# Kernel tuning notes

Measured on AMD Instinct MI355X. Metric: run time of the kernel, lower is better.

The kernel has to match this reference:

```python
import jax
import jax.numpy as jnp
from jax import lax

D_MODEL = 1024
BATCH = 8
SEQ = 4096
DEPTH = 4

GRID_W = 64
CTX_LEN = 256
N_MOD = 9
D_FF = 2816
DEEPNORM_ALPHA = (2.0 * DEPTH) ** 0.25
DEEPNORM_BETA = (8.0 * DEPTH) ** -0.25
LN_EPS = 1e-6

GLA_HEADS = 4
GLA_DK = 32
GLA_DV = 64
GLA_GATE_RANK = 16
GLA_GATE_TAU = 16.0
GLA_CHUNK = 64
GLA_W = GLA_HEADS * GLA_DV

SWA_Q_HEADS = 8
SWA_KV_HEADS = 2
SWA_HEAD_DIM = 64
SWA_WINDOW = 128
SWA_BLOCK = 128
SWA_W = SWA_Q_HEADS * SWA_HEAD_DIM
ROPE_BASE = 10000.0

RWKV_HEADS = 4
RWKV_N = 64
RWKV_DECAY_RANK = 64
RWKV_A_RANK = 64
RWKV_GATE_RANK = 128
RWKV_GN_EPS = 64e-5
RWKV_W = RWKV_HEADS * RWKV_N
RWKV_SIZES = (RWKV_W, RWKV_W, RWKV_W, RWKV_DECAY_RANK, RWKV_DECAY_RANK,
              RWKV_A_RANK, RWKV_A_RANK, RWKV_GATE_RANK)
RWKV_IN = 3 * RWKV_W + 2 * RWKV_DECAY_RANK + 2 * RWKV_A_RANK + RWKV_GATE_RANK

IN_SIZES = (GLA_HEADS * GLA_DK, GLA_HEADS * GLA_DK, GLA_W, GLA_W, GLA_GATE_RANK, GLA_GATE_RANK,
            SWA_W, SWA_KV_HEADS * SWA_HEAD_DIM, SWA_KV_HEADS * SWA_HEAD_DIM, RWKV_IN)
D_IN = (2 * GLA_HEADS * GLA_DK + 2 * GLA_W + 2 * GLA_GATE_RANK
        + SWA_W + 2 * SWA_KV_HEADS * SWA_HEAD_DIM + RWKV_IN)
D_MIX = GLA_W + SWA_W + RWKV_W


def split_cols(t, sizes):
    parts, start = [], 0
    for s in sizes:
        parts.append(t[..., start:start + s])
        start += s
    return parts


def flip(t):
    return t[:, ::-1]


def layer_norm(x, g, b):
    xf = x.astype(jnp.float32)
    mu = jnp.mean(xf, axis=-1, keepdims=True)
    var = jnp.mean(jnp.square(xf - mu), axis=-1, keepdims=True)
    y = (xf - mu) * lax.rsqrt(var + LN_EPS) * g.astype(jnp.float32) + b.astype(jnp.float32)
    return y.astype(x.dtype)


def post_norm(x, h, g, b):
    return layer_norm(DEEPNORM_ALPHA * x + h, g, b)


def adaln_params(cvec, w, b):
    m = jax.nn.silu(cvec) @ w + b
    return m.reshape(cvec.shape[0], 1, N_MOD, D_MODEL)


def modulate(h, m, i):
    return h * (1.0 + m[:, :, 3 * i + 1]) + m[:, :, 3 * i]


def swiglu(u, wg, wu, wd):
    return (jax.nn.silu(u @ wg) * (u @ wu)) @ wd


def half_ffn(h, m, i, wg, wu, wd, g, b):
    u = modulate(h, m, i)
    return post_norm(h, 0.5 * m[:, :, 3 * i + 2] * swiglu(u, wg, wu, wd), g, b)


def centred_shift(f):
    zero = jnp.zeros_like(f[:, :1])
    prev = jnp.concatenate([zero, f[:, :-1]], axis=1)
    nxt = jnp.concatenate([f[:, 1:], zero], axis=1)
    return 0.5 * (prev + nxt)


def axial_rope(t, row, col):
    half = t.shape[-1] // 2
    quarter = half // 2
    inv_freq = ROPE_BASE ** (-jnp.arange(quarter, dtype=jnp.float32) / quarter)

    def rotate(seg, pos):
        ang = pos.astype(jnp.float32)[:, None] * inv_freq
        cos = jnp.cos(ang)[None, :, None, :]
        sin = jnp.sin(ang)[None, :, None, :]
        s1 = seg[..., :quarter].astype(jnp.float32)
        s2 = seg[..., quarter:].astype(jnp.float32)
        return jnp.concatenate([s1 * cos - s2 * sin, s1 * sin + s2 * cos], axis=-1)

    out = jnp.concatenate([rotate(t[..., :half], row), rotate(t[..., half:], col)], axis=-1)
    return out.astype(t.dtype)


def sink_softmax(s, sink):
    sink = sink.astype(jnp.float32)
    m = jnp.maximum(jnp.max(s, axis=-1, keepdims=True), sink)
    p = jnp.exp(s - m)
    return p / (jnp.sum(p, axis=-1, keepdims=True) + jnp.exp(sink - m))


def bidirectional(scan_fn, fwd, bwd, s0_f, s0_b):
    y_f, s_f = scan_fn(*fwd, s0_f)
    y_b, s_b = scan_fn(*[flip(t) for t in bwd], s0_b)
    return y_f + flip(y_b), s_f, s_b


def gla_chunk_scan(q, k, v, log_g, s0):
    bsz, n, h, _ = q.shape
    dv = v.shape[-1]
    nc = n // GLA_CHUNK

    def chunks(t):
        t = t.astype(jnp.float32).reshape(bsz, nc, GLA_CHUNK, h, t.shape[-1])
        return jnp.moveaxis(t, 1, 0)

    pos = jnp.arange(GLA_CHUNK)
    lower = (pos[:, None] >= pos[None, :])[None, :, :, None, None]

    def step(S, inp):
        qc, kc, vc, gc = inp
        b = jnp.cumsum(gc, axis=1)
        rel = jnp.exp(jnp.where(lower, b[:, :, None] - b[:, None, :], -jnp.inf))
        att = jnp.einsum('bihd,bjhd,bijhd->bhij', qc, kc, rel)
        o = (jnp.einsum('bhij,bjhe->bihe', att, vc)
             + jnp.einsum('bihd,bhde->bihe', qc * jnp.exp(b), S))
        b_last = b[:, -1]
        S = (jnp.exp(b_last)[..., None] * S
             + jnp.einsum('bjhd,bjhe->bhde', kc * jnp.exp(b_last[:, None] - b), vc))
        return S, o

    S, o = lax.scan(step, s0, (chunks(q), chunks(k), chunks(v), chunks(log_g)))
    return jnp.moveaxis(o, 0, 1).reshape(bsz, n, h, dv), S


def gla_features(parts, gate_up, gate_bias):
    qa, ka, va, ga, zf, zb = parts
    bsz, n, _ = qa.shape
    q = qa.reshape(bsz, n, GLA_HEADS, GLA_DK) * (GLA_DK ** -0.5)
    k = ka.reshape(bsz, n, GLA_HEADS, GLA_DK)
    v = va.reshape(bsz, n, GLA_HEADS, GLA_DV)
    log_g = []
    for d, z in enumerate((zf, zb)):
        lg = jax.nn.log_sigmoid((z @ gate_up[d] + gate_bias[d]).astype(jnp.float32)) / GLA_GATE_TAU
        log_g.append(lg.reshape(bsz, n, GLA_HEADS, GLA_DK))
    return q, k, v, ga, log_g[0], log_g[1]


def gla_output(o, ga, norm_g):
    bsz, n = o.shape[:2]
    o = o * lax.rsqrt(jnp.mean(jnp.square(o), axis=-1, keepdims=True) + LN_EPS)
    o = o.reshape(bsz, n, GLA_W) * norm_g
    return (o * jax.nn.silu(ga)).astype(ga.dtype)


def swa_latent(q, k, v, k_ctx, v_ctx, sink):
    bsz, n, hq, hd = q.shape
    grp = hq // SWA_KV_HEADS
    nb = n // SWA_BLOCK
    scale = hd ** -0.5
    pad = ((0, 0), (SWA_BLOCK, SWA_BLOCK), (0, 0), (0, 0))
    kp, vp = jnp.pad(k, pad), jnp.pad(v, pad)
    qb = jnp.moveaxis(q.reshape(bsz, nb, SWA_BLOCK, SWA_KV_HEADS, grp, hd), 1, 0)
    sink_b = sink.reshape(SWA_KV_HEADS, grp)[None, :, :, None, None]

    def block(args):
        i, qi = args
        kb = lax.dynamic_slice_in_dim(kp, i * SWA_BLOCK, 3 * SWA_BLOCK, axis=1)
        vb = lax.dynamic_slice_in_dim(vp, i * SWA_BLOCK, 3 * SWA_BLOCK, axis=1)
        qpos = i * SWA_BLOCK + jnp.arange(SWA_BLOCK)
        kpos = (i - 1) * SWA_BLOCK + jnp.arange(3 * SWA_BLOCK)
        valid = ((jnp.abs(kpos[None, :] - qpos[:, None]) <= SWA_WINDOW)
                 & (kpos >= 0)[None, :] & (kpos < n)[None, :])
        s_loc = jnp.einsum('bqhgd,bkhd->bhgqk', qi, kb, preferred_element_type=jnp.float32) * scale
        s_loc = jnp.where(valid, s_loc, -jnp.inf)
        s_ctx = jnp.einsum('bqhgd,bkhd->bhgqk', qi, k_ctx, preferred_element_type=jnp.float32) * scale
        p = sink_softmax(jnp.concatenate([s_loc, s_ctx], axis=-1), sink_b).astype(v.dtype)
        return (jnp.einsum('bhgqk,bkhd->bqhgd', p[..., :3 * SWA_BLOCK], vb)
                + jnp.einsum('bhgqk,bkhd->bqhgd', p[..., 3 * SWA_BLOCK:], v_ctx))

    o = lax.map(block, (jnp.arange(nb), qb))
    return jnp.moveaxis(o, 0, 1).reshape(bsz, n, hq * hd)


def swa_context(q, k, v, sink):
    bsz, lc, hq, hd = q.shape
    grp = hq // SWA_KV_HEADS
    qg = q.reshape(bsz, lc, SWA_KV_HEADS, grp, hd)
    s = jnp.einsum('bqhgd,bkhd->bhgqk', qg, k, preferred_element_type=jnp.float32) * (hd ** -0.5)
    p = sink_softmax(s, sink.reshape(SWA_KV_HEADS, grp)[None, :, :, None, None]).astype(v.dtype)
    return jnp.einsum('bhgqk,bkhd->bqhgd', p, v).reshape(bsz, lc, hq * hd)


def rwkv7_scan(r, decay, k, v, kk, a, s0):
    def step(S, inp):
        r_t, w_t, k_t, v_t, kk_t, a_t = inp
        S = (S * w_t[:, :, None, :]
             - jnp.einsum('bhvk,bhk->bhv', S, kk_t)[..., None] * (kk_t * a_t)[:, :, None, :]
             + v_t[..., None] * k_t[:, :, None, :])
        return S, jnp.einsum('bhvk,bhk->bhv', S, r_t)

    xs = tuple(jnp.moveaxis(t.astype(jnp.float32), 1, 0) for t in (r, decay, k, v, kk, a))
    S, y = lax.scan(step, s0, xs)
    return jnp.moveaxis(y, 0, 1), S


def rwkv_features(f, mu, w0, w_up, a0, a_up, g_up, k_k, k_a):
    f = f + mu * (centred_shift(f) - f)
    r, k, v, zwf, zwb, zaf, zab, zg = split_cols(f, RWKV_SIZES)
    bsz, n, _ = f.shape

    def heads(t):
        return t.reshape(bsz, n, RWKV_HEADS, RWKV_N)

    kk = heads((k * k_k).astype(jnp.float32))
    kk = kk / jnp.maximum(jnp.sqrt(jnp.sum(jnp.square(kk), axis=-1, keepdims=True)), 1e-12)
    per_dir = []
    for d, (zw, za) in enumerate(((zwf, zaf), (zwb, zab))):
        w = -jax.nn.softplus(-(w0[d] + jnp.tanh(zw) @ w_up[d])) - 0.5
        decay = jnp.exp(-jnp.exp(w.astype(jnp.float32)))
        a = jax.nn.sigmoid(a0[d] + za @ a_up[d])
        k_d = k * (1.0 + (a - 1.0) * k_a)
        per_dir.append((heads(decay), heads(k_d), heads(a)))
    g = jax.nn.sigmoid(zg) @ g_up
    return heads(r), heads(v), kk, per_dir, g


def rwkv_mix(feats, s0_f, s0_b):
    r, v, kk, ((w_f, k_f, a_f), (w_b, k_b, a_b)), _ = feats
    return bidirectional(rwkv7_scan, (r, w_f, k_f, v, kk, a_f), (r, w_b, k_b, v, kk, a_b), s0_f, s0_b)


def rwkv_output(y, feats, r_k, gn_g, gn_b):
    r, v, _, ((_, k_f, _), (_, k_b, _)), g = feats
    bsz, n = y.shape[:2]
    mu = jnp.mean(y, axis=-1, keepdims=True)
    var = jnp.mean(jnp.square(y - mu), axis=-1, keepdims=True)
    yn = ((y - mu) * lax.rsqrt(var + RWKV_GN_EPS)).reshape(bsz, n, RWKV_W) * gn_g + gn_b
# ... rest of the reference not shown
```

## Files before the change

kernel.hip:

```cpp
#include <hip/hip_runtime.h>
#include <hip/hip_cooperative_groups.h>
#include <cstdio>
#include <cstdint>
namespace cg = cooperative_groups;
namespace pg8 {
#define PG8_LAS __attribute__((address_space(3)))
typedef unsigned short bf16_t;
typedef short bf16x8 __attribute__((ext_vector_type(8)));
typedef float f32x4 __attribute__((ext_vector_type(4)));
typedef unsigned u32x4 __attribute__((ext_vector_type(4)));
constexpr int BM = 256, BK = 64, HALF = 128, HTB = HALF * BK * 2  , STAGE_BYTES = 8 * HTB, NXCD = 8, WGM = 8;

__host__ __device__ __forceinline__ int lds_byte(int r, int c) { const int st = (r >> 4) * 2 + (c >> 5), rr = r & 15, cc = c & 31, ob = rr * 64 + cc * 2; return st * 1024 + (ob ^ (((ob >> 9) & 1) << 5)); }
__host__ __device__ __forceinline__ void stage_rc(int b, int& R, int& C) { const int st = b / 1024, sb = b % 1024, swz = sb ^ (((sb >> 9) & 1) << 5); R = (st >> 1) * 16 + swz / 64; C = (st & 1) * 32 + (swz % 64) / 2; }
__host__ __device__ __forceinline__ int perm32(int rho) { const int n = rho >> 4, i = rho & 15; return 8 * (i >> 2) + 4 * n + (i & 3); }

struct Unit { int pm, pn; };
struct Gemm { const bf16_t* A; const bf16_t* Bt; int M, N, K; };

struct StaticOrder {
    int nM, nN, nwg, G, c;
    __host__ __device__ void init(int M, int N, int G_, int c_) { nM = M / BM; nN = N / BM; nwg = nM * nN; G = G_; c = c_; }
    __host__ __device__ bool next(int i, Unit& u) const {
        const long L = (long)i * G + c; if (L >= nwg) return false;
// ... 21 lines not shown
#pragma unroll
            for (int m = 0; m < 4; ++m) {
                bf16_t* rowp = O + (size_t)(row0 + ai * HALF + m * 16) * ldc + col0;
                float h[8];
#pragma unroll
                for (int n = 0; n < 2; ++n)
#pragma unroll
                    for (int e = 0; e < 4; ++e) { const float g = acc[ai][0][m][n][e], up = acc[ai][1][m][n][e]; h[4 * n + e] = g * fast_sigmoid(g) * up; }
                u32x4 w; w.x = cvt_pk_bf16(h[0], h[1]); w.y = cvt_pk_bf16(h[2], h[3]); w.z = cvt_pk_bf16(h[4], h[5]); w.w = cvt_pk_bf16(h[6], h[7]);
                *(u32x4*)rowp = w;
            }
    }
};
struct EpiStore {
    static constexpr bool PERM = true, AFTER_DRAIN = false;
    bf16_t* O; int ldc;
    __device__ __forceinline__ void operator()(const f32x4 (&acc)[2][2][4][2], const Unit& u, int wr, int wc, int fr, int fq) const {
        const int row0 = u.pm * BM + wr * 64 + fr, col0 = u.pn * BM + wc * 32 + 8 * fq;
#pragma unroll
        for (int ai = 0; ai < 2; ++ai)
#pragma unroll
            for (int m = 0; m < 4; ++m) {
                bf16_t* rowp = O + (size_t)(row0 + ai * HALF + m * 16) * ldc + col0;
#pragma unroll
                for (int bj = 0; bj < 2; ++bj) { const f32x4 v0 = acc[ai][bj][m][0], v1 = acc[ai][bj][m][1];
                    u32x4 w; w.x = cvt_pk_bf16(v0[0], v0[1]); w.y = cvt_pk_bf16(v0[2], v0[3]); w.z = cvt_pk_bf16(v1[0], v1[1]); w.w = cvt_pk_bf16(v1[2], v1[3]);
                    *(u32x4*)(rowp + bj * HALF) = w; }
            }
    }
};
struct EpiResid {
    static constexpr bool PERM = false, AFTER_DRAIN = false;
    const float* src_lat; const float* src_ctx; float* dst_lat; float* dst_ctx; const float* gate  ; float alpha, coef;
    __device__ __forceinline__ void operator()(const f32x4 (&acc)[2][2][4][2], const Unit& u, int wr, int wc, int fr, int fq) const {
        const bool ctx = u.pm >= 128; const int bi = ctx ? 8 : (u.pm >> 4);
        const float* src = ctx ? src_ctx + (size_t)(u.pm - 128) * BM * 1024 : src_lat + (size_t)u.pm * BM * 1024;
        float* dst = ctx ? dst_ctx + (size_t)(u.pm - 128) * BM * 1024 : dst_lat + (size_t)u.pm * BM * 1024;
        const float* gp = gate + (size_t)bi * 9216;
        const int col0 = u.pn * BM + wc * 32 + 4 * fq;
        f32x4 gv[2][2];
#pragma unroll
        for (int bj = 0; bj < 2; ++bj)
#pragma unroll
            for (int n = 0; n < 2; ++n) gv[bj][n] = *(const f32x4*)(gp + col0 + bj * HALF + n * 16) * coef;
#pragma unroll
        for (int ai = 0; ai < 2; ++ai)
#pragma unroll
            for (int m = 0; m < 4; ++m) { const size_t off = (size_t)(ai * HALF + wr * 64 + m * 16 + fr) * 1024 + col0;
#pragma unroll
                for (int bj = 0; bj < 2; ++bj)
#pragma unroll
                    for (int n = 0; n < 2; ++n) { const f32x4 s = *(const f32x4*)(src + off + bj * HALF + n * 16);
                        *(f32x4*)(dst + off + bj * HALF + n * 16) = s * alpha + gv[bj][n] * acc[ai][bj][m][n]; } }
    }
};
struct EpiLora {
    static constexpr bool PERM = true, AFTER_DRAIN = false;
    _Float16* O; const float* w0; const float* a0; const float* gbias;
    template <int MODE> __device__ __forceinline__ void tile(const f32x4 (&acc)[2][2][4][2], const Unit& u, int wr, int wc, int fr, int fq, const float* bias) const {
        const int row0 = u.pm * BM + wr * 64 + fr, lc0 = wc * 32 + 8 * fq;
        float bv[2][8];
#pragma unroll
        for (int bj = 0; bj < 2; ++bj)
#pragma unroll
            for (int e = 0; e < 8; ++e) bv[bj][e] = (MODE == 2) ? 0.f : bias[lc0 + bj * HALF + e];
#pragma unroll
        for (int ai = 0; ai < 2; ++ai)
#pragma unroll
            for (int m = 0; m < 4; ++m) {
                _Float16* rowp = O + (size_t)(row0 + ai * HALF + m * 16) * 1536 + u.pn * BM + lc0;
#pragma unroll
                for (int bj = 0; bj < 2; ++bj) {
                    f16x8 o;
#pragma unroll
                    for (int e = 0; e < 8; ++e) { const float x = acc[ai][bj][m][e >> 2][e & 3] + bv[bj][e]; float r;
                        if (MODE == 0) r = __expf(-__expf(log_sigmoid(x) - 0.5f));
                        else if (MODE == 1) r = fast_sigmoid(x);
                        else if (MODE == 2) r = x;
                        else r = log_sigmoid(x) * (1.0f / 16.0f);
                        o[e] = (_Float16)r; }
                    *(f16x8*)(rowp + bj * HALF) = o;
                }
            }
    }
    __device__ __forceinline__ void operator()(const f32x4 (&acc)[2][2][4][2], const Unit& u, int wr, int wc, int fr, int fq) const {
        const int pn = u.pn;
// ... 116 lines not shown
#undef PG8_STAGE
#undef PG8_LDA
#undef PG8_LDB
#undef PG8_MMA
#undef PG8_WAIT_V
#undef PG8_WAIT_L
#undef PG8_BAR
#undef PG8_SCHED
}
}

#define LAS __attribute__((address_space(3)))
typedef unsigned short bf16;
typedef float f32x4 __attribute__((ext_vector_type(4)));
typedef float f32x2 __attribute__((ext_vector_type(2)));
typedef short bf16x8 __attribute__((ext_vector_type(8)));
typedef short bf16x4 __attribute__((ext_vector_type(4)));
typedef unsigned v4u __attribute__((ext_vector_type(4)));
typedef unsigned v2u __attribute__((ext_vector_type(2)));
typedef _Float16 h2 __attribute__((ext_vector_type(2)));
typedef _Float16 h4 __attribute__((ext_vector_type(4)));
typedef _Float16 h8 __attribute__((ext_vector_type(8)));

constexpr int DM = 1024, NBATCH = 8, SEQ = 4096, CTXL = 256, DEPTH = 4, DFF = 2816, DIN = 2720, DINP = 2816;
constexpr int ML = NBATCH * SEQ, MC = NBATCH * CTXL, MA = ML + MC;
constexpr int LORA_K = 512, LORA_N = 1536;
constexpr float ALPHA = 1.681792830507429f;
constexpr float LN_EPS = 1e-6f;
constexpr int PC_GQ = 0, PC_GK = 128, PC_GV = 256, PC_GG = 512, PC_ZF = 768, PC_SQ = 800, PC_SK = 1312, PC_SV = 1440, PC_RW = 1568;
constexpr int LC_DEC = 0, LC_A = 512, LC_G = 1024, LC_LG = 1280;
constexpr int RF_R = 0, RF_K = 256, RF_V = 512, RF_KK = 768;

constexpr size_t MiB = 1u << 20;
constexpr size_t WS_MOD = 1 * MiB;
constexpr size_t WS_WGU1 = 3 * MiB;
constexpr size_t WS_WD1 = WS_WGU1 + 11 * MiB;
constexpr size_t WS_WGU2 = WS_WD1 + 6 * MiB;
constexpr size_t WS_WD2 = WS_WGU2 + 11 * MiB;
constexpr size_t WS_WIN = WS_WD2 + 6 * MiB;
constexpr size_t WS_WOUT = WS_WIN + 6 * MiB;
constexpr size_t WS_WLORA = WS_WOUT + 2 * MiB;
constexpr size_t WS_XC = WS_WLORA + 2 * MiB;
constexpr size_t WS_U = WS_XC + 8 * MiB;
constexpr size_t WS_HID = WS_U + 68 * MiB;
constexpr size_t WS_LO = WS_HID + 187 * MiB;
constexpr size_t WS_RF = WS_LO + 102 * MiB;
constexpr size_t WS_YO = WS_RF + 68 * MiB;
constexpr size_t WS_KV = WS_YO + 68 * MiB;
constexpr size_t WS_ST = WS_KV + 17 * MiB;
constexpr size_t WS_DEC = WS_ST + 17 * MiB;
constexpr size_t WS_END = WS_DEC + 1 * MiB;
constexpr int LDS_BYTES = 135168;

struct Args { const float* in[31]; float* out; unsigned char* ws; };
enum { I_X = 0, I_C, I_CTX, I_CCTX, I_WADA, I_BADA, I_F1G, I_F1U, I_F1D, I_F2G, I_F2U, I_F2D, I_LNG, I_LNB, I_WIN, I_WOUT, I_GUP, I_GBIAS, I_GNORM, I_SINK,
       I_MU, I_W0, I_WUP, I_A0, I_AUP, I_GUPR, I_KK, I_KA, I_RK, I_GNG, I_GNB };

__device__ __forceinline__ unsigned f2bf(float f) { unsigned u = __builtin_bit_cast(unsigned, f); return (u + 0x7fffu + ((u >> 16) & 1u)) >> 16; }
__device__ __forceinline__ unsigned pk2(float lo, float hi) { return f2bf(lo) | (f2bf(hi) << 16); }
__device__ __forceinline__ float bf2f(unsigned short u) { return __builtin_bit_cast(float, (unsigned)u << 16); }
__device__ __forceinline__ float bflo(unsigned u) { return __builtin_bit_cast(float, u << 16); }
__device__ __forceinline__ float bfhi(unsigned u) { return __builtin_bit_cast(float, u & 0xffff0000u); }
__device__ __forceinline__ float sigmoidf_(float x) { return 1.0f / (1.0f + __expf(-x)); }
__device__ __forceinline__ int otid() { int t = threadIdx.x; asm volatile("" : "+v"(t)); return t; }
__device__ __forceinline__ int obid() { int t = blockIdx.x; asm volatile("" : "+s"(t)); return t; }
__device__ __forceinline__ int ogdim() { int t = gridDim.x; asm volatile("" : "+s"(t)); return t; }
// ... 77 lines not shown
    for (int ci = gt; ci < LORA_N * LORA_K / 8; ci += NGT) {
        const int n = ci >> 6, k8 = (ci & 63) * 8; float v[8];
#pragma unroll
        for (int e = 0; e < 8; ++e) v[e] = 0.f;
        const float* src = nullptr; int stride = 0;
        if (n < 256)       { if (k8 < 64)                 { src = wup + (size_t)k8 * 256 + n; stride = 256; } }
        else if (n < 512)  { if (k8 >= 64 && k8 < 128)    { src = wup + 64 * 256 + (size_t)(k8 - 64) * 256 + (n - 256); stride = 256; } }
        else if (n < 768)  { if (k8 >= 128 && k8 < 192)   { src = aup + (size_t)(k8 - 128) * 256 + (n - 512); stride = 256; } }
        else if (n < 1024) { if (k8 >= 192 && k8 < 256)   { src = aup + 64 * 256 + (size_t)(k8 - 192) * 256 + (n - 768); stride = 256; } }
        else if (n < 1280) { if (k8 >= 256 && k8 < 384)   { src = gup + (size_t)(k8 - 256) * 256 + (n - 1024); stride = 256; } }
        else if (n < 1408) { if (k8 >= 384 && k8 < 400)   { src = ggu + (size_t)(k8 - 384) * 128 + (n - 1280); stride = 128; } }
        else               { if (k8 >= 400 && k8 < 416)   { src = ggu + 16 * 128 + (size_t)(k8 - 400) * 128 + (n - 1408); stride = 128; } }
        if (src) {
#pragma unroll
            for (int e = 0; e < 8; ++e) v[e] = src[(size_t)e * stride]; }
        v4u o; o.x = pk2(v[0], v[1]); o.y = pk2(v[2], v[3]); o.z = pk2(v[4], v[5]); o.w = pk2(v[6], v[7]);
        *(v4u*)((bf16*)(ws + WS_WLORA) + (size_t)n * LORA_K + k8) = o;
    }
}

__device__ __forceinline__ float* xrow_ptr(float* xlat, float* xctx, int row) { return row < ML ? xlat + (size_t)row * 1024 : xctx + (size_t)(row - ML) * 1024; }
__device__ __forceinline__ int row_bi(int row) { return row < ML ? (row >> 12) : 8; }

__device__ __forceinline__ void phase_mod0(const Args& a, const float* MOD, bf16* U) {
    const int lane = otid() & 63, gw = obid() * 8 + (otid() >> 6), NGW = ogdim() * 8;
    for (int row = gw; row < MA; row += NGW) {
        const float* xr = row < ML ? a.in[I_X] + (size_t)row * 1024 : a.in[I_CTX] + (size_t)(row - ML) * 1024;
        const float* mp = MOD + (size_t)row_bi(row) * 9216;
#pragma unroll
        for (int j = 0; j < 4; ++j) { const int c = 4 * lane + 256 * j; const f32x4 v = *(const f32x4*)(xr + c), sh = *(const f32x4*)(mp + c), sc = *(const f32x4*)(mp + 1024 + c);
            const f32x4 o = v * (sc + 1.0f) + sh; v2u w; w.x = pk2(o.x, o.y); w.y = pk2(o.z, o.w); *(v2u*)(U + (size_t)row * 1024 + c) = w; }
    }
}
__device__ __forceinline__ void phase_ln(float* xlat, float* xctx, const float* lng, const float* lnb, const float* modn, bf16* U, int nrows, bool write_u) {
    const int lane = otid() & 63, gw = obid() * 8 + (otid() >> 6), NGW = ogdim() * 8;
    for (int row = gw; row < nrows; row += NGW) {
        float* xr = xrow_ptr(xlat, xctx, row);
        f32x4 v[4]; float s = 0.f;
#pragma unroll
        for (int j = 0; j < 4; ++j) { v[j] = *(const f32x4*)(xr + 4 * lane + 256 * j); s += (v[j].x + v[j].y) + (v[j].z + v[j].w); }
        const float mean = wave_sum(s) * (1.0f / 1024.0f); float s2 = 0.f;
#pragma unroll
        for (int j = 0; j < 4; ++j) { v[j] = v[j] - mean; s2 += (v[j].x * v[j].x + v[j].y * v[j].y) + (v[j].z * v[j].z + v[j].w * v[j].w); }
        const float rstd = 1.0f / sqrtf(wave_sum(s2) * (1.0f / 1024.0f) + LN_EPS);
        const float* mp = modn + (size_t)row_bi(row) * 9216;
#pragma unroll
        for (int j = 0; j < 4; ++j) { const int c = 4 * lane + 256 * j; const f32x4 h = v[j] * rstd * *(const f32x4*)(lng + c) + *(const f32x4*)(lnb + c);
            *(f32x4*)(xr + c) = h;
            if (write_u) { const f32x4 sh = *(const f32x4*)(mp + c), sc = *(const f32x4*)(mp + 1024 + c); const f32x4 o = h * (sc + 1.0f) + sh;
                v2u w; w.x = pk2(o.x, o.y); w.y = pk2(o.z, o.w); *(v2u*)(U + (size_t)row * 1024 + c) = w; } }
    }
}

__device__ __forceinline__ void phase_features(const Args& a, int l, bf16* P, _Float16* RF, bf16* AP, LAS unsigned char* lds) {
    LAS f32x2* tab = (LAS f32x2*)lds;
    const int tid = otid(), lane = tid & 63;
    for (int i = tid; i < 1024; i += 512) { const int pos = i >> 4, fi = i & 15; const float inv = exp2f(-(float)fi * (13.287712379549449f / 16.0f)); const float ang = (float)pos * inv;
        tab[i] = (f32x2){cosf(ang), sinf(ang)}; }
    __syncthreads();
    const float* mu = a.in[I_MU] + l * 1152; const float* kkw = a.in[I_KK] + l * 256;
    const int gw = obid() * 8 + (tid >> 6), NGW = ogdim() * 8;
    for (int row = gw; row < MA; row += NGW) {
        const bool lat = row < ML; const int t = lat ? (row & 4095) : ((row - ML) & 255); const int len = lat ? SEQ : CTXL;
        bf16* pr = P + (size_t)row * DINP;
        const float hp = t > 0 ? 0.5f : 0.f, hn = t < len - 1 ? 0.5f : 0.f;
        const bf16* rw = pr + PC_RW; const bf16* rwp = t > 0 ? rw - DINP : rw; const bf16* rwn = t < len - 1 ? rw + DINP : rw;
        _Float16* rf = RF + (size_t)row * 1024; bf16* ap = AP + (size_t)row * LORA_K;
#pragma unroll
        for (int j = 0; j < 9; ++j) {
            const int col = 2 * (lane + 64 * j);
            const unsigned uc = *(const unsigned*)(rw + col), up = *(const unsigned*)(rwp + col), un = *(const unsigned*)(rwn + col);
            const f32x2 m2 = *(const f32x2*)(mu + col);
            const float c0 = bflo(uc), c1 = bfhi(uc);
            const float f0 = c0 + m2.x * (hp * bflo(up) + hn * bflo(un) - c0), f1 = c1 + m2.y * (hp * bfhi(up) + hn * bfhi(un) - c1);
            if (j < 2) { *(h2*)(rf + RF_R + col) = (h2){(_Float16)f0, (_Float16)f1}; }
            else if (j < 4) { const int kc = col - 256; *(h2*)(rf + RF_K + kc) = (h2){(_Float16)f0, (_Float16)f1};
                const f32x2 kw = *(const f32x2*)(kkw + kc); const float q0 = f0 * kw.x, q1 = f1 * kw.y; float ss = q0 * q0 + q1 * q1;
#pragma unroll
                for (int o = 1; o < 32; o <<= 1) ss += __shfl_xor(ss, o);
                const float inv = 1.0f / fmaxf(sqrtf(ss), 1e-12f);
                *(h2*)(rf + RF_KK + kc) = (h2){(_Float16)(q0 * inv), (_Float16)(q1 * inv)}; }
            else if (j < 6) { *(h2*)(rf + RF_V + (col - 512)) = (h2){(_Float16)f0, (_Float16)f1}; }
            else if (j == 6) { *(unsigned*)(ap + (col - 768)) = pk2(tanhf(f0), tanhf(f1)); }
            else if (j == 7) { *(unsigned*)(ap + 128 + (col - 896)) = pk2(f0, f1); }
            else { *(unsigned*)(ap + 256 + (col - 1024)) = pk2(sigmoidf_(f0), sigmoidf_(f1)); }
        }
        { unsigned z = 0u; if (lane < 16) z = *(const unsigned*)(pr + PC_ZF + 2 * lane); *(unsigned*)(ap + 384 + 2 * lane) = z; }
#pragma unroll
        for (int j = 0; j < 5; ++j) {
            const int head = 2 * j + (lane >> 5), pi = lane & 31, fi = pi & 15;
            const int d1 = pi < 16 ? pi : 16 + pi, pos = pi < 16 ? (t >> 6) : (t & 63);
            bf16* hb = pr + (head < 8 ? PC_SQ + head * 64 : PC_SK + (head - 8) * 64);
            const float x1 = bf2f(hb[d1]), x2 = bf2f(hb[d1 + 16]);
            float o1 = x1, o2 = x2;
            if (lat) { const f32x2 cs = tab[pos * 16 + fi]; o1 = x1 * cs.x - x2 * cs.y; o2 = x1 * cs.y + x2 * cs.x; }
            if (head < 8) { o1 *= 0.125f; o2 *= 0.125f; }
            if (lat || head < 8) { hb[d1] = (bf16)f2bf(o1); hb[d1 + 16] = (bf16)f2bf(o2); }
        }
    }
}

__device__ __forceinline__ void phase_rwkv(const Args& a, int l, const _Float16* RF, const _Float16* LO, _Float16* YO, LAS unsigned char* lds) {
    constexpr int T = 32, SF = 336, NCH = (CTXL + SEQ) / T;
    LAS float* buf = (LAS float*)lds; LAS float* ybuf = buf + 2 * T * SF;
    const int tid = otid(), wave = __builtin_amdgcn_readfirstlane(tid >> 6), lane = tid & 63;
    for (int unit = obid(); unit < 256; unit += ogdim()) {
        const int chain = unit >> 2, rq = unit & 3, b = chain >> 3, h = (chain >> 1) & 3, dir = chain & 1;
        _Float16* Y = YO + (size_t)dir * MA * 256;
        const int ltid = tid - 256, lstep = ltid >> 3, lkq = ltid & 7, cols = h * 64 + 8 * lkq;
        float ka[8];
        if (wave >= 4) {
#pragma unroll
            for (int e = 0; e < 8; ++e) ka[e] = a.in[I_KA][l * 256 + cols + e]; }
        auto step_row = [&](int s) -> int { if (s < CTXL) return ML + b * CTXL + (dir ? CTXL - 1 - s : s); const int tq = s - CTXL; return b * SEQ + (dir ? SEQ - 1 - tq : tq); };
        h8 cr8, ck8, cv8, cq8, cw8, ca8, nr8, nk8, nv8, nq8, nw8, na8;
#define RW_LOAD(c, R8, K8, V8, Q8, W8, A8) do { const int row_ = step_row((c) * T + lstep); \
            const _Float16* rf_ = RF + (size_t)row_ * 1024 + cols; const _Float16* lo_ = LO + (size_t)row_ * 1536 + dir * 256 + cols; \
            R8 = *(const h8*)(rf_ + RF_R); K8 = *(const h8*)(rf_ + RF_K); V8 = *(const h8*)(rf_ + RF_V); Q8 = *(const h8*)(rf_ + RF_KK); \
            W8 = *(const h8*)(lo_ + LC_DEC); A8 = *(const h8*)(lo_ + LC_A); } while (0)
#define RW_WRITE(c, R8, K8, V8, Q8, W8, A8) do { LAS float* d_ = buf + ((c) & 1) * T * SF + lstep * SF + 8 * lkq; \
            _Pragma("unroll") for (int e = 0; e < 8; ++e) { const float kk_ = (float)Q8[e], av_ = (float)A8[e], kv_ = (float)K8[e]; \
                d_[e] = kk_; d_[64 + e] = (float)W8[e]; d_[128 + e] = kk_ * av_; d_[192 + e] = kv_ * (1.0f + (av_ - 1.0f) * ka[e]); d_[256 + e] = (float)R8[e]; } \
            if ((lkq >> 1) == rq) { LAS float* dv_ = buf + ((c) & 1) * T * SF + lstep * SF + 320 + (lkq & 1) * 8; \
                _Pragma("unroll") for (int e = 0; e < 8; ++e) dv_[e] = (float)V8[e]; } } while (0)
        auto flush_y = [&](int c) {
            const int row = step_row(c * T + lstep);
            const LAS float* yb = ybuf + (c & 1) * T * 16 + lstep * 16 + 2 * lkq;
            *(h2*)(Y + (size_t)row * 256 + h * 64 + rq * 16 + 2 * lkq) = (h2){(_Float16)yb[0], (_Float16)yb[1]};
        };
        f32x4 S = (f32x4){0.f, 0.f, 0.f, 0.f};
        const int kg = lane & 15, ri = wave * 4 + (lane >> 4);
        if (wave >= 4) { RW_LOAD(0, cr8, ck8, cv8, cq8, cw8, ca8); RW_WRITE(0, cr8, ck8, cv8, cq8, cw8, ca8); RW_LOAD(1, cr8, ck8, cv8, cq8, cw8, ca8); }
        __syncthreads();
        for (int c = 0; c < NCH; ++c) {
            if (wave >= 4) {
                if (c + 2 < NCH) RW_LOAD(c + 2, nr8, nk8, nv8, nq8, nw8, na8);
                if (c + 1 < NCH) RW_WRITE(c + 1, cr8, ck8, cv8, cq8, cw8, ca8);
                if (c > 0) flush_y(c - 1);
                cr8 = nr8; ck8 = nk8; cv8 = nv8; cq8 = nq8; cw8 = nw8; ca8 = na8;
            } else {
                const LAS float* bc = buf + (c & 1) * T * SF + 4 * kg; LAS float* yb = ybuf + (c & 1) * T * 16 + ri;
#pragma unroll 8
                for (int s = 0; s < T; ++s) {
                    const LAS float* p = bc + s * SF;
                    const f32x4 kk4 = *(const LAS f32x4*)p, w4 = *(const LAS f32x4*)(p + 64), b4 = *(const LAS f32x4*)(p + 128), kd4 = *(const LAS f32x4*)(p + 192), r4 = *(const LAS f32x4*)(p + 256);
                    const float vv = bc[s * SF + 320 - 4 * kg + ri];
                    float pd = (S.x * kk4.x + S.y * kk4.y) + (S.z * kk4.z + S.w * kk4.w);
                    const float sa = allred16(pd);
                    S = S * w4 + (kd4 * vv - b4 * sa);
                    float qd = (S.x * r4.x + S.y * r4.y) + (S.z * r4.z + S.w * r4.w);
                    const float y = allred16(qd);
                    if (kg == 0) yb[s * 16] = y;
                }
            }
            asm volatile("s_waitcnt lgkmcnt(0)" ::: "memory"); __builtin_amdgcn_s_barrier(); asm volatile("" ::: "memory");
        }
        if (wave >= 4) flush_y(NCH - 1);
        __syncthreads();
    }
#undef RW_LOAD
#undef RW_WRITE
}

template <int CTRL> __device__ __forceinline__ float dpp0_f(float x) { return __builtin_bit_cast(float, __builtin_amdgcn_update_dpp(0, __builtin_bit_cast(int, x), CTRL, 0xF, 0xF, true)); }
__device__ __forceinline__ void phase_gla_a(int l, bf16* P, const _Float16* LO, _Float16* YO, _Float16* KV, float* DEC, LAS unsigned char* lds) {
    LAS bf16* Vt = (LAS bf16*)lds;
    LAS bf16* KhT = Vt + 4 * 64 * 72;
    const int tid = otid(), wave = __builtin_amdgcn_readfirstlane(tid >> 6), lane = tid & 63, r = lane & 15, kq = lane >> 4, h = wave >> 1, dir = wave & 1;
    LAS bf16* Vh = Vt + h * 64 * 72; LAS bf16* Kw = KhT + wave * 32 * 72;
    for (int unit = obid(); unit < 544; unit += ogdim()) {
        const int b = unit / 68, cc = unit % 68; const int row0 = cc < 4 ? ML + b * CTXL + cc * 64 : b * SEQ + (cc - 4) * 64;
        const int u = ((b * 4 + h) * 2 + dir) * 68 + cc;
        __syncthreads();
        {   const int j = tid >> 3, c8 = tid & 7; const bf16* src = P + (size_t)(row0 + j) * DINP + PC_GV;
#pragma unroll
            for (int q = 0; q < 4; ++q) { const int col = 8 * (c8 + 8 * q); const v4u v8 = *(const v4u*)(src + col);
                LAS bf16* vd = Vt + (col >> 6) * 64 * 72 + (col & 63) * 72 + j;
                vd[0 * 72] = (bf16)(v8.x & 0xffffu); vd[1 * 72] = (bf16)(v8.x >> 16); vd[2 * 72] = (bf16)(v8.y & 0xffffu); vd[3 * 72] = (bf16)(v8.y >> 16);
                vd[4 * 72] = (bf16)(v8.z & 0xffffu); vd[5 * 72] = (bf16)(v8.z >> 16); vd[6 * 72] = (bf16)(v8.w & 0xffffu); vd[7 * 72] = (bf16)(v8.w >> 16); } }
        v4u q8[4], k8[4]; h8 g8[4];
#pragma unroll
        for (int ib = 0; ib < 4; ++ib) { const size_t row = (size_t)(row0 + 16 * ib + r);
            q8[ib] = *(const v4u*)(P + row * DINP + PC_GQ + h * 32 + 8 * kq); k8[ib] = *(const v4u*)(P + row * DINP + PC_GK + h * 32 + 8 * kq);
            g8[ib] = *(const h8*)(LO + row * 1536 + LC_LG + dir * 128 + h * 32 + 8 * kq); }
        __syncthreads();
        float pre[4][8], G[8];
#pragma unroll
        for (int e = 0; e < 8; ++e) { float carry = 0.f;
#pragma unroll
// ... 287 lines not shown
            const unsigned tg = og / nx;
            if (og + 1u == (tg + 1u) * nx) xb_add(&bar[XB_TOPGEN], 1u);
            else XB_SPIN(xb_ld(&bar[XB_TOPGEN]) == tg, bar);
            __builtin_amdgcn_fence(__ATOMIC_ACQUIRE, "agent");
            xb_add(&bar[XB_XGEN(b.x)], 1u);
            asm volatile("s_waitcnt vmcnt(0)" ::: "memory");
        } else {
            XB_SPIN(xb_ld(&bar[XB_XGEN(b.x)]) == gen, bar);
            __builtin_amdgcn_fence(__ATOMIC_ACQUIRE, "agent");
            asm volatile("s_waitcnt vmcnt(0)" ::: "memory");
        }
    }
    __syncthreads();
}

#define GSYNC() do { XcdBarrier xb_; xb_.bar = (unsigned*)a.ws; xb_.x = xb_xcc_id(); xb_.st = (volatile LAS unsigned*)(lds + 133120); xcd_barrier(xb_); } while (0)
#ifndef REP_RWKV
#define REP_RWKV 1
#endif
#ifndef REP_GLA
#define REP_GLA 1
#endif
#ifndef REP_SWA
#define REP_SWA 1
#endif
#ifndef REP_UP
#define REP_UP 1
#endif
__global__ void __launch_bounds__(512, 2) mega_fwd(Args a) {
    extern __shared__ __attribute__((aligned(16))) unsigned char lds_raw[];
    cg::grid_group grid = cg::this_grid();
    LAS unsigned char* lds = (LAS unsigned char*)lds_raw;
    unsigned char* ws = a.ws;
    float* MOD = (float*)(ws + WS_MOD);
    float* XL = a.out; float* XC = (float*)(ws + WS_XC);
    bf16* U = (bf16*)(ws + WS_U); bf16* HID = (bf16*)(ws + WS_HID);
    _Float16* LO = (_Float16*)(ws + WS_LO); _Float16* RF = (_Float16*)(ws + WS_RF); _Float16* YO = (_Float16*)(ws + WS_YO);

    { volatile LAS unsigned* st = (volatile LAS unsigned*)(lds + 133120); if (threadIdx.x < 2) st[threadIdx.x] = 0u; }
    __syncthreads();
    (void)xcd_barrier_post((unsigned*)ws, (volatile LAS unsigned*)(lds + 133120));
    phase_adaln(a, MOD, lds);
    __syncthreads();
    phase_convert(a, 0, ws, lds);
    grid.sync();
    phase_mod0(a, MOD, U);
    GSYNC();
    for (int l = 0; l < DEPTH; ++l) {
        const bool last = (l == DEPTH - 1);
        asm volatile("" : "+s"(ws));
        const float* modl = MOD + (size_t)l * 9 * 9216;
        const float* lng = a.in[I_LNG] + l * 3 * 1024; const float* lnb = a.in[I_LNB] + l * 3 * 1024;
        for (int rep = 0; rep < REP_UP; ++rep) { pg8::Gemm g{U, (const bf16*)(ws + WS_WGU1), MA, 2 * DFF, 1024}; pg8::StaticOrder S; S.init(MA, 2 * DFF, ogdim(), obid());
          pg8::EpiSwiglu E{HID, DFF}; pg8::gemm_phase<pg8::EpiSwiglu, pg8::StaticOrder, true, true>(lds, g, S, E); }
        GSYNC();
        { pg8::Gemm g{HID, (const bf16*)(ws + WS_WD1), MA, 1024, DFF}; pg8::StaticOrder S; S.init(MA, 1024, ogdim(), obid());
          pg8::EpiResid E{l == 0 ? a.in[I_X] : XL, l == 0 ? a.in[I_CTX] : XC, XL, XC, modl + 2 * 1024, ALPHA, 0.5f};
          pg8::gemm_phase<pg8::EpiResid, pg8::StaticOrder, true, true>(lds, g, S, E); }
        GSYNC();
        phase_ln(XL, XC, lng, lnb, modl + 3 * 1024, U, MA, true);
        GSYNC();
        { pg8::Gemm g{U, (const bf16*)(ws + WS_WIN), MA, DINP, 1024}; pg8::StaticOrder S; S.init(MA, DINP, ogdim(), obid());
          pg8::EpiStore E{HID, DINP}; pg8::gemm_phase<pg8::EpiStore, pg8::StaticOrder, true, true>(lds, g, S, E); }
        GSYNC();
        phase_features(a, l, HID, RF, U, lds);
        GSYNC();
        { pg8::Gemm g{U, (const bf16*)(ws + WS_WLORA), MA, LORA_N, LORA_K}; pg8::StaticOrder S; S.init(MA, LORA_N, ogdim(), obid());
          pg8::EpiLora E{LO, a.in[I_W0] + l * 512, a.in[I_A0] + l * 512, a.in[I_GBIAS] + l * 256};
          pg8::gemm_phase<pg8::EpiLora, pg8::StaticOrder, true, true>(lds, g, S, E); }
        GSYNC();
        phase_gla_a(l, HID, LO, YO, (_Float16*)(ws + WS_KV), (float*)(ws + WS_DEC), lds);
        __syncthreads();
        for (int rep = 0; rep < REP_SWA; ++rep) { phase_swa(a, l, HID, U, !last, lds); __syncthreads(); }
        GSYNC();
        phase_gla_b((const _Float16*)(ws + WS_KV), (const float*)(ws + WS_DEC), (bf16*)(ws + WS_ST));
        for (int rep = 0; rep < REP_RWKV; ++rep) { phase_rwkv(a, l, RF, LO, YO, lds); __syncthreads(); }
        GSYNC();
        phase_gla_c(HID, (const bf16*)(ws + WS_ST), YO);
        GSYNC();
        phase_assemble(a, l, HID, RF, LO, YO, U, last ? ML : MA);
        GSYNC();
        const int Mo = last ? ML : MA;
        { pg8::Gemm g{U, (const bf16*)(ws + WS_WOUT), Mo, 1024, 1024}; pg8::StaticOrder S; S.init(Mo, 1024, ogdim(), obid());
          pg8::EpiResid E{XL, XC, XL, XC, modl + 5 * 1024, ALPHA, 1.0f};
          pg8::gemm_phase<pg8::EpiResid, pg8::StaticOrder, true, true>(lds, g, S, E); }
        GSYNC();
        phase_ln(XL, XC, lng + 1024, lnb + 1024, modl + 6 * 1024, U, Mo, true);
        GSYNC();
        { pg8::Gemm g{U, (const bf16*)(ws + WS_WGU2), Mo, 2 * DFF, 1024}; pg8::StaticOrder S; S.init(Mo, 2 * DFF, ogdim(), obid());
          pg8::EpiSwiglu E{HID, DFF}; pg8::gemm_phase<pg8::EpiSwiglu, pg8::StaticOrder, true, true>(lds, g, S, E); }
        GSYNC();
        { pg8::Gemm g{HID, (const bf16*)(ws + WS_WD2), Mo, 1024, DFF}; pg8::StaticOrder S; S.init(Mo, 1024, ogdim(), obid());
          pg8::EpiResid E{XL, XC, XL, XC, modl + 8 * 1024, ALPHA, 0.5f};
          pg8::gemm_phase<pg8::EpiResid, pg8::StaticOrder, true, true>(lds, g, S, E); }
        GSYNC();
        phase_ln(XL, XC, lng + 2048, lnb + 2048, MOD + (size_t)(last ? l : l + 1) * 9 * 9216, U, Mo, !last);
        if (!last) { __syncthreads(); phase_convert(a, l + 1, ws, lds); }
        GSYNC();
    }
}

extern "C" void kernel_launch(void* const* d_in, const int* in_sizes, int n_in, void* d_out, int out_size, void* d_ws, size_t ws_size, hipStream_t stream) {
    static int grid = 0;
    if (grid == 0) {
        if (n_in != 31 || out_size != ML * DM || ws_size < WS_END) { fprintf(stderr, "kernel_launch: unexpected problem (n_in %d, out %d, ws %zu need %zu)\n", n_in, out_size, ws_size, (size_t)WS_END); grid = -1; return; }
        int dev = 0, cus = 0, per_cu = 0;
        hipGetDevice(&dev); hipDeviceGetAttribute(&cus, hipDeviceAttributeMultiprocessorCount, dev);
        if (hipFuncSetAttribute((const void*)mega_fwd, hipFuncAttributeMaxDynamicSharedMemorySize, LDS_BYTES) != hipSuccess) { fprintf(stderr, "kernel_launch: hipFuncSetAttribute failed\n"); grid = -1; return; }
        if (hipOccupancyMaxActiveBlocksPerMultiprocessor(&per_cu, (const void*)mega_fwd, 512, LDS_BYTES) != hipSuccess || per_cu < 1) { fprintf(stderr, "kernel_launch: occupancy query says %d\n", per_cu); per_cu = 1; }
        (void)hipGetLastError();
        grid = cus * per_cu;
    }
    if (grid < 0) return;
    if (hipMemsetAsync(d_ws, 0, 65536, stream) != hipSuccess) { fprintf(stderr, "kernel_launch: memset failed\n"); return; }
    Args a{};
    for (int i = 0; i < 31; ++i) a.in[i] = (const float*)d_in[i];
    a.out = (float*)d_out; a.ws = (unsigned char*)d_ws;
    void* args[] = {&a};
    const hipError_t e = hipLaunchCooperativeKernel((const void*)mega_fwd, dim3(grid), dim3(512), args, LDS_BYTES, stream);
    if (e != hipSuccess) fprintf(stderr, "kernel_launch: cooperative launch failed: %s (grid %d)\n", hipGetErrorString(e), grid);
}
```

Measured before the change: 12.40 ms.

## Defer LayerNorm writeback into residual epilogue; software-pipeline RWKV recurrence loads

The LayerNorm phase now stores only per-row mean and rstd and stops writing the normalized fp32 residual back to global memory, except on the final layer. The next residual GEMM epilogue rebuilds the normalized value from the raw residual and those stats, which removes one full fp32 read-modify-write of the stream per sublayer. Separately, the RWKV scan gets triple-buffered producer staging and hand-scheduled inline-asm LDS reads that overlap the next step's loads with the current recurrence step. This adds stats traffic, more complex epilogues, and fragile asm that relies on T == 32.

```diff
diff --git a/kernel.hip b/kernel.hip
--- a/kernel.hip
+++ b/kernel.hip
@@ -77,26 +77,32 @@
 struct EpiResid {
     static constexpr bool PERM = false, AFTER_DRAIN = false;
     const float* src_lat; const float* src_ctx; float* dst_lat; float* dst_ctx; const float* gate  ; float alpha, coef;
+    const float* stats; const float* lg; const float* lb; int use_ln;
     __device__ __forceinline__ void operator()(const f32x4 (&acc)[2][2][4][2], const Unit& u, int wr, int wc, int fr, int fq) const {
         const bool ctx = u.pm >= 128; const int bi = ctx ? 8 : (u.pm >> 4);
         const float* src = ctx ? src_ctx + (size_t)(u.pm - 128) * BM * 1024 : src_lat + (size_t)u.pm * BM * 1024;
         float* dst = ctx ? dst_ctx + (size_t)(u.pm - 128) * BM * 1024 : dst_lat + (size_t)u.pm * BM * 1024;
         const float* gp = gate + (size_t)bi * 9216;
         const int col0 = u.pn * BM + wc * 32 + 4 * fq;
-        f32x4 gv[2][2];
+        float mean[2][4], rstd[2][4];
+#pragma unroll
+        for (int ai = 0; ai < 2; ++ai)
+#pragma unroll
+            for (int m = 0; m < 4; ++m) { mean[ai][m] = 0.f; rstd[ai][m] = 1.f;
+                if (use_ln) { typedef float f32x2s __attribute__((ext_vector_type(2))); const f32x2s st = *(const f32x2s*)(stats + 2 * (size_t)(u.pm * BM + ai * HALF + wr * 64 + m * 16 + fr)); mean[ai][m] = st.x; rstd[ai][m] = st.y; } }
 #pragma unroll
         for (int bj = 0; bj < 2; ++bj)
 #pragma unroll
-            for (int n = 0; n < 2; ++n) gv[bj][n] = *(const f32x4*)(gp + col0 + bj * HALF + n * 16) * coef;
-#pragma unroll
-        for (int ai = 0; ai < 2; ++ai)
-#pragma unroll
-            for (int m = 0; m < 4; ++m) { const size_t off = (size_t)(ai * HALF + wr * 64 + m * 16 + fr) * 1024 + col0;
-#pragma unroll
-                for (int bj = 0; bj < 2; ++bj)
-#pragma unroll
-                    for (int n = 0; n < 2; ++n) { const f32x4 s = *(const f32x4*)(src + off + bj * HALF + n * 16);
-                        *(f32x4*)(dst + off + bj * HALF + n * 16) = s * alpha + gv[bj][n] * acc[ai][bj][m][n]; } }
+            for (int n = 0; n < 2; ++n) { const int cc = col0 + bj * HALF + n * 16;
+                const f32x4 gv = *(const f32x4*)(gp + cc) * coef; f32x4 ga = (f32x4){alpha, alpha, alpha, alpha}, ba = (f32x4){0.f, 0.f, 0.f, 0.f};
+                if (use_ln) { ga = *(const f32x4*)(lg + cc) * alpha; ba = *(const f32x4*)(lb + cc) * alpha; }
+#pragma unroll
+                for (int ai = 0; ai < 2; ++ai)
+#pragma unroll
+                    for (int m = 0; m < 4; ++m) { const size_t off = (size_t)(ai * HALF + wr * 64 + m * 16 + fr) * 1024 + cc;
+                        const f32x4 sv = *(const f32x4*)(src + off);
+                        *(f32x4*)(dst + off) = (sv - mean[ai][m]) * rstd[ai][m] * ga + ba + gv * acc[ai][bj][m][n]; }
+                asm volatile("" ::: "memory"); }
     }
 };
 struct EpiLora {
@@ -279,6 +285,7 @@
 constexpr int RF_R = 0, RF_K = 256, RF_V = 512, RF_KK = 768;
 
 constexpr size_t MiB = 1u << 20;
+constexpr size_t WS_STATS = 131072;
 constexpr size_t WS_MOD = 1 * MiB;
 constexpr size_t WS_WGU1 = 3 * MiB;
 constexpr size_t WS_WD1 = WS_WGU1 + 11 * MiB;
@@ -422,7 +429,7 @@
             const f32x4 o = v * (sc + 1.0f) + sh; v2u w; w.x = pk2(o.x, o.y); w.y = pk2(o.z, o.w); *(v2u*)(U + (size_t)row * 1024 + c) = w; }
     }
 }
-__device__ __forceinline__ void phase_ln(float* xlat, float* xctx, const float* lng, const float* lnb, const float* modn, bf16* U, int nrows, bool write_u) {
+__device__ __forceinline__ void phase_ln(float* xlat, float* xctx, const float* lng, const float* lnb, const float* modn, bf16* U, int nrows, bool write_u, float* stats, bool write_x) {
     const int lane = otid() & 63, gw = obid() * 8 + (otid() >> 6), NGW = ogdim() * 8;
     for (int row = gw; row < nrows; row += NGW) {
         float* xr = xrow_ptr(xlat, xctx, row);
@@ -434,9 +441,10 @@
         for (int j = 0; j < 4; ++j) { v[j] = v[j] - mean; s2 += (v[j].x * v[j].x + v[j].y * v[j].y) + (v[j].z * v[j].z + v[j].w * v[j].w); }
         const float rstd = 1.0f / sqrtf(wave_sum(s2) * (1.0f / 1024.0f) + LN_EPS);
         const float* mp = modn + (size_t)row_bi(row) * 9216;
+        if (lane == 0) *(f32x2*)(stats + 2 * (size_t)row) = (f32x2){mean, rstd};
 #pragma unroll
         for (int j = 0; j < 4; ++j) { const int c = 4 * lane + 256 * j; const f32x4 h = v[j] * rstd * *(const f32x4*)(lng + c) + *(const f32x4*)(lnb + c);
-            *(f32x4*)(xr + c) = h;
+            if (write_x) *(f32x4*)(xr + c) = h;
             if (write_u) { const f32x4 sh = *(const f32x4*)(mp + c), sc = *(const f32x4*)(mp + 1024 + c); const f32x4 o = h * (sc + 1.0f) + sh;
                 v2u w; w.x = pk2(o.x, o.y); w.y = pk2(o.z, o.w); *(v2u*)(U + (size_t)row * 1024 + c) = w; } }
     }
@@ -503,7 +511,7 @@
 #pragma unroll
             for (int e = 0; e < 8; ++e) ka[e] = a.in[I_KA][l * 256 + cols + e]; }
         auto step_row = [&](int s) -> int { if (s < CTXL) return ML + b * CTXL + (dir ? CTXL - 1 - s : s); const int tq = s - CTXL; return b * SEQ + (dir ? SEQ - 1 - tq : tq); };
-        h8 cr8, ck8, cv8, cq8, cw8, ca8, nr8, nk8, nv8, nq8, nw8, na8;
+        h8 s0r, s0k, s0v, s0q, s0w, s0a, s1r, s1k, s1v, s1q, s1w, s1a, s2r, s2k, s2v, s2q, s2w, s2a;
 #define RW_LOAD(c, R8, K8, V8, Q8, W8, A8) do { const int row_ = step_row((c) * T + lstep); \
             const _Float16* rf_ = RF + (size_t)row_ * 1024 + cols; const _Float16* lo_ = LO + (size_t)row_ * 1536 + dir * 256 + cols; \
             R8 = *(const h8*)(rf_ + RF_R); K8 = *(const h8*)(rf_ + RF_K); V8 = *(const h8*)(rf_ + RF_V); Q8 = *(const h8*)(rf_ + RF_KK); \
@@ -520,31 +528,62 @@
         };
         f32x4 S = (f32x4){0.f, 0.f, 0.f, 0.f};
         const int kg = lane & 15, ri = wave * 4 + (lane >> 4);
-        if (wave >= 4) { RW_LOAD(0, cr8, ck8, cv8, cq8, cw8, ca8); RW_WRITE(0, cr8, ck8, cv8, cq8, cw8, ca8); RW_LOAD(1, cr8, ck8, cv8, cq8, cw8, ca8); }
-        __syncthreads();
-        for (int c = 0; c < NCH; ++c) {
-            if (wave >= 4) {
-                if (c + 2 < NCH) RW_LOAD(c + 2, nr8, nk8, nv8, nq8, nw8, na8);
-                if (c + 1 < NCH) RW_WRITE(c + 1, cr8, ck8, cv8, cq8, cw8, ca8);
+#define RW_BAR() do { asm volatile("s_waitcnt lgkmcnt(0)" ::: "memory"); __builtin_amdgcn_s_barrier(); asm volatile("" ::: "memory"); } while (0)
+#define LSET(c, P) RW_LOAD(c, P##r, P##k, P##v, P##q, P##w, P##a)
+#define WSET(c, P) RW_WRITE(c, P##r, P##k, P##v, P##q, P##w, P##a)
+        if (wave >= 4) {
+            LSET(0, s0); WSET(0, s0); LSET(1, s1); LSET(2, s2);
+            RW_BAR();
+            for (int c = 0; c < NCH; c += 3) {
+                if (c + 3 < NCH) LSET(c + 3, s0);
+                if (c + 1 < NCH) WSET(c + 1, s1);
                 if (c > 0) flush_y(c - 1);
-                cr8 = nr8; ck8 = nk8; cv8 = nv8; cq8 = nq8; cw8 = nw8; ca8 = na8;
-            } else {
-                const LAS float* bc = buf + (c & 1) * T * SF + 4 * kg; LAS float* yb = ybuf + (c & 1) * T * 16 + ri;
-#pragma unroll 8
-                for (int s = 0; s < T; ++s) {
-                    const LAS float* p = bc + s * SF;
-                    const f32x4 kk4 = *(const LAS f32x4*)p, w4 = *(const LAS f32x4*)(p + 64), b4 = *(const LAS f32x4*)(p + 128), kd4 = *(const LAS f32x4*)(p + 192), r4 = *(const LAS f32x4*)(p + 256);
-                    const float vv = bc[s * SF + 320 - 4 * kg + ri];
-                    float pd = (S.x * kk4.x + S.y * kk4.y) + (S.z * kk4.z + S.w * kk4.w);
-                    const float sa = allred16(pd);
-                    S = S * w4 + (kd4 * vv - b4 * sa);
-                    float qd = (S.x * r4.x + S.y * r4.y) + (S.z * r4.z + S.w * r4.w);
-                    const float y = allred16(qd);
-                    if (kg == 0) yb[s * 16] = y;
+                RW_BAR();
+                if (c + 1 < NCH) {
+                    if (c + 4 < NCH) LSET(c + 4, s1);
+                    if (c + 2 < NCH) WSET(c + 2, s2);
+                    flush_y(c);
+                    RW_BAR();
+                }
+                if (c + 2 < NCH) {
+                    if (c + 5 < NCH) LSET(c + 5, s2);
+                    if (c + 3 < NCH) WSET(c + 3, s0);
+                    flush_y(c + 1);
+                    RW_BAR();
                 }
             }
-            asm volatile("s_waitcnt lgkmcnt(0)" ::: "memory"); __builtin_amdgcn_s_barrier(); asm volatile("" ::: "memory");
+        } else {
+            RW_BAR();
+            for (int c = 0; c < NCH; ++c) {
+                const LAS float* bc = buf + (c & 1) * T * SF + 4 * kg; const LAS float* vb = buf + (c & 1) * T * SF + 320 + ri;
+                LAS float* yw = (kg == 0) ? (ybuf + (c & 1) * T * 16 + ri) : (ybuf + 2 * T * 16 + lane);
+                f32x4 Akk, Aw, Ab, Akd, Ar, Bkk, Bw, Bb, Bkd, Br, Ckk, Cw, Cb, Ckd, Cr; float Av, Bv, Cv;
+                const unsigned bca = (unsigned)(uintptr_t)bc, vba = (unsigned)(uintptr_t)vb, ywa = (unsigned)(uintptr_t)yw;
+#define RW_LD(X, s_) asm volatile("ds_read_b128 %0, %7 offset:%9\n\tds_read_b128 %1, %7 offset:%10\n\tds_read_b128 %2, %7 offset:%11\n\tds_read_b128 %3, %7 offset:%12\n\tds_read_b128 %4, %7 offset:%13\n\tds_read_b32 %5, %8 offset:%9" \
+                    : "=&v"(X##kk), "=&v"(X##w), "=&v"(X##b), "=&v"(X##kd), "=&v"(X##r), "=&v"(X##v), "+v"(S) : "v"(bca), "v"(vba), "n"((s_) * SF * 4), "n"((s_) * SF * 4 + 256), "n"((s_) * SF * 4 + 512), "n"((s_) * SF * 4 + 768), "n"((s_) * SF * 4 + 1024))
+#define RW_WAIT(X) asm volatile("s_waitcnt lgkmcnt(0)" : "+v"(X##kk), "+v"(X##w), "+v"(X##b), "+v"(X##kd), "+v"(X##r), "+v"(X##v), "+v"(S))
+#define RW_YW(s_, Y_) asm volatile("ds_write_b32 %0, %1 offset:%2" :: "v"(ywa), "v"(Y_), "n"((s_) * 64) : "memory")
+#define RW_DOT(V_, W_) ((V_.x * W_.x + V_.y * W_.y) + (V_.z * W_.z + V_.w * W_.w))
+#define RW_BODY(s_, X, Xn, Xnn, Xp) do { if ((s_) < T) { float yp_ = 0.f; \
+                    if ((s_) > 0) yp_ = allred16(RW_DOT(S, Xp##r)); \
+                    const f32x4 u_ = S * X##w + X##kd * X##v; const float sa_ = allred16(RW_DOT(S, X##kk)); S = u_ - X##b * sa_; \
+                    if ((s_) + 1 < T) RW_WAIT(Xn); if ((s_) > 0) RW_YW((s_) - 1, yp_); if ((s_) + 2 < T) RW_LD(Xnn, (s_) + 2); } } while (0)
+                RW_LD(A, 0); RW_LD(B, 1); RW_WAIT(A);
+#pragma unroll
+                for (int s = 0; s < T + 2; s += 3) { RW_BODY(s, A, B, C, C); RW_BODY(s + 1, B, C, A, A); RW_BODY(s + 2, C, A, B, B); }
+                { const float yl_ = allred16(RW_DOT(S, Br)); RW_YW(T - 1, yl_); }
+                static_assert(T == 32, "the tail above assumes (T - 1) % 3 == 1");
+#undef RW_WAIT
+#undef RW_YW
+#undef RW_LD
+#undef RW_DOT
+#undef RW_BODY
+                RW_BAR();
+            }
         }
+#undef LSET
+#undef WSET
+#undef RW_BAR
         if (wave >= 4) flush_y(NCH - 1);
         __syncthreads();
     }
@@ -898,7 +937,7 @@
     cg::grid_group grid = cg::this_grid();
     LAS unsigned char* lds = (LAS unsigned char*)lds_raw;
     unsigned char* ws = a.ws;
-    float* MOD = (float*)(ws + WS_MOD);
+    float* MOD = (float*)(ws + WS_MOD); float* STATS = (float*)(ws + WS_STATS);
     float* XL = a.out; float* XC = (float*)(ws + WS_XC);
     bf16* U = (bf16*)(ws + WS_U); bf16* HID = (bf16*)(ws + WS_HID);
     _Float16* LO = (_Float16*)(ws + WS_LO); _Float16* RF = (_Float16*)(ws + WS_RF); _Float16* YO = (_Float16*)(ws + WS_YO);
@@ -921,10 +960,10 @@
           pg8::EpiSwiglu E{HID, DFF}; pg8::gemm_phase<pg8::EpiSwiglu, pg8::StaticOrder, true, true>(lds, g, S, E); }
         GSYNC();
         { pg8::Gemm g{HID, (const bf16*)(ws + WS_WD1), MA, 1024, DFF}; pg8::StaticOrder S; S.init(MA, 1024, ogdim(), obid());
-          pg8::EpiResid E{l == 0 ? a.in[I_X] : XL, l == 0 ? a.in[I_CTX] : XC, XL, XC, modl + 2 * 1024, ALPHA, 0.5f};
+          pg8::EpiResid E{l == 0 ? a.in[I_X] : XL, l == 0 ? a.in[I_CTX] : XC, XL, XC, modl + 2 * 1024, ALPHA, 0.5f, STATS, lng - 1024, lnb - 1024, l > 0 ? 1 : 0};
           pg8::gemm_phase<pg8::EpiResid, pg8::StaticOrder, true, true>(lds, g, S, E); }
         GSYNC();
-        phase_ln(XL, XC, lng, lnb, modl + 3 * 1024, U, MA, true);
+        phase_ln(XL, XC, lng, lnb, modl + 3 * 1024, U, MA, true, STATS, false);
         GSYNC();
         { pg8::Gemm g{U, (const bf16*)(ws + WS_WIN), MA, DINP, 1024}; pg8::StaticOrder S; S.init(MA, DINP, ogdim(), obid());
           pg8::EpiStore E{HID, DINP}; pg8::gemm_phase<pg8::EpiStore, pg8::StaticOrder, true, true>(lds, g, S, E); }
@@ -948,19 +987,19 @@
         GSYNC();
         const int Mo = last ? ML : MA;
         { pg8::Gemm g{U, (const bf16*)(ws + WS_WOUT), Mo, 1024, 1024}; pg8::StaticOrder S; S.init(Mo, 1024, ogdim(), obid());
-          pg8::EpiResid E{XL, XC, XL, XC, modl + 5 * 1024, ALPHA, 1.0f};
+          pg8::EpiResid E{XL, XC, XL, XC, modl + 5 * 1024, ALPHA, 1.0f, STATS, lng, lnb, 1};
           pg8::gemm_phase<pg8::EpiResid, pg8::StaticOrder, true, true>(lds, g, S, E); }
         GSYNC();
-        phase_ln(XL, XC, lng + 1024, lnb + 1024, modl + 6 * 1024, U, Mo, true);
+        phase_ln(XL, XC, lng + 1024, lnb + 1024, modl + 6 * 1024, U, Mo, true, STATS, false);
         GSYNC();
         { pg8::Gemm g{U, (const bf16*)(ws + WS_WGU2), Mo, 2 * DFF, 1024}; pg8::StaticOrder S; S.init(Mo, 2 * DFF, ogdim(), obid());
           pg8::EpiSwiglu E{HID, DFF}; pg8::gemm_phase<pg8::EpiSwiglu, pg8::StaticOrder, true, true>(lds, g, S, E); }
         GSYNC();
         { pg8::Gemm g{HID, (const bf16*)(ws + WS_WD2), Mo, 1024, DFF}; pg8::StaticOrder S; S.init(Mo, 1024, ogdim(), obid());
-          pg8::EpiResid E{XL, XC, XL, XC, modl + 8 * 1024, ALPHA, 0.5f};
+          pg8::EpiResid E{XL, XC, XL, XC, modl + 8 * 1024, ALPHA, 0.5f, STATS, lng + 1024, lnb + 1024, 1};
           pg8::gemm_phase<pg8::EpiResid, pg8::StaticOrder, true, true>(lds, g, S, E); }
         GSYNC();
-        phase_ln(XL, XC, lng + 2048, lnb + 2048, MOD + (size_t)(last ? l : l + 1) * 9 * 9216, U, Mo, !last);
+        phase_ln(XL, XC, lng + 2048, lnb + 2048, MOD + (size_t)(last ? l : l + 1) * 9 * 9216, U, Mo, !last, STATS, last);
         if (!last) { __syncthreads(); phase_convert(a, l + 1, ws, lds); }
         GSYNC();
     }
```

New measurement: 11.24 ms. -9.3%, faster.
